# Optimization experiments

Hardware: AMD Instinct MI355X
Metric: run time of the kernel (lower is better)

Reference implementation:

```python
"""Hybrid bidirectional encoder trunk: DEPTH layers, each = sandwich-normed parallel
head-group token mixer (short gated conv | multi-scale pooling | 2-D Fourier |
chunked spatial-gating MLP) followed by a sandwich-normed SwiGLU FFN.

Inputs:  x (BATCH, SEQ, D_MODEL) float32, plus per-layer stacked parameters.
Output:  (BATCH, SEQ, D_MODEL)
"""
import jax, jax.numpy as jnp
from jax import lax

D_MODEL = 1024
BATCH = 8
SEQ = 8192
DEPTH = 2

MIX_WIDTH = D_MODEL
N_MIXERS = 4
GROUP_WIDTH = MIX_WIDTH // N_MIXERS
HEAD_DIM = 64
HEADS_PER_GROUP = GROUP_WIDTH // HEAD_DIM
CONV_WIDTH = 3
POOL_WINDOWS = (2, 4, 8, 16)
POOL_CH = GROUP_WIDTH // len(POOL_WINDOWS)
CHUNK = 128
D_FF = -(-8 * D_MODEL // (3 * 256)) * 256
N_PROJ_SLICES = 7
PROJ_WIDTH = N_PROJ_SLICES * GROUP_WIDTH
EPS = 1e-6


def rmsnorm(x, g):
    xf = x.astype(jnp.float32)
    y = xf * lax.rsqrt(jnp.mean(xf * xf, axis=-1, keepdims=True) + EPS)
    return (y * g.astype(jnp.float32)).astype(x.dtype)


def layernorm_noaffine(x):
    xf = x.astype(jnp.float32)
    mu = jnp.mean(xf, axis=-1, keepdims=True)
    xc = xf - mu
    y = xc * lax.rsqrt(jnp.mean(xc * xc, axis=-1, keepdims=True) + EPS)
    return y.astype(x.dtype)


def short_conv(z, w):
    zp = jnp.pad(z, ((0, 0), (1, 1), (0, 0)))
    return zp[:, :-2] * w[0] + zp[:, 1:-1] * w[1] + zp[:, 2:] * w[2]


def multiscale_pool(p, pool_w, pool_scale):
    B, S, _ = p.shape
    pf = p.astype(jnp.float32)
    cs = jnp.concatenate([jnp.zeros_like(pf[:, :1]), jnp.cumsum(pf, axis=1)], axis=1)
    t = jnp.arange(S)
    outs = []
    for g, w in enumerate(POOL_WINDOWS):
        lo = jnp.clip(t - w // 2, 0, S)
        hi = jnp.clip(t + w // 2, 0, S)
        sl = slice(g * POOL_CH, (g + 1) * POOL_CH)
        csg = cs[..., sl]
        cnt = (hi - lo).astype(jnp.float32)[None, :, None]
        mean = (jnp.take(csg, hi, axis=1) - jnp.take(csg, lo, axis=1)) / cnt
        outs.append(mean - pf[..., sl])
    d = jnp.stack(outs, axis=2).astype(p.dtype)
    y = jnp.einsum("bsgc,gcd->bsgd", d, pool_w).reshape(B, S, GROUP_WIDTH)
    return y * pool_scale


def fourier_mix(f, fourier_w):
    B, S, _ = f.shape
    fh = f.astype(jnp.float32).reshape(B, S, HEADS_PER_GROUP, HEAD_DIM)
    spec = jnp.fft.fft2(fh, axes=(1, 3), norm="ortho").real.astype(f.dtype)
    return jnp.einsum("bshc,hcd->bshd", spec, fourier_w).reshape(B, S, GROUP_WIDTH)


def spatial_gate(u, v, spatial_w, spatial_b):
    B, S, _ = u.shape
    n = S // CHUNK
    vh = layernorm_noaffine(v.reshape(B, S, HEADS_PER_GROUP, HEAD_DIM))
    vh = vh.reshape(B, n, CHUNK, HEADS_PER_GROUP, HEAD_DIM)
    s = jnp.einsum("hpq,bnqhc->bnphc", spatial_w, vh) + spatial_b.T[None, None, :, :, None]
    return u * s.reshape(B, S, GROUP_WIDTH)


def hybrid_mixer(h, w_in, conv_w, pool_w, pool_scale, fourier_w, spatial_w, spatial_b,
                 group_norm_gain, w_out):
    B, S, _ = h.shape
    proj = h @ w_in
    b_gate, c_gate, z, p, f, u, v = jnp.split(proj, N_PROJ_SLICES, axis=-1)
    y_conv = b_gate * short_conv(c_gate * z, conv_w)
    y_pool = multiscale_pool(p, pool_w, pool_scale)
    y_four = fourier_mix(f, fourier_w)
    y_gmlp = spatial_gate(u, v, spatial_w, spatial_b)
    y = jnp.stack([y_conv, y_pool, y_four, y_gmlp], axis=2)
    y = rmsnorm(y, group_norm_gain.reshape(N_MIXERS, GROUP_WIDTH)).reshape(B, S, MIX_WIDTH)
    return y @ w_out


def swiglu(h, w_gate, w_up, w_down):
    return (jax.nn.silu(h @ w_gate) * (h @ w_up)) @ w_down


def setup_inputs(seed: int = 0) -> dict:
    key = jax.random.key(seed)
    ks = jax.random.split(key, 17)

    def nrm(k, shape, scale):
        return jax.random.normal(k, shape, jnp.float32) * scale

    def gain(k, shape):
        return 1.0 + nrm(k, shape, 0.05)

    return {
        "x": nrm(ks[0], (BATCH, SEQ, D_MODEL), 1.0),
        "pre_mix_gain": gain(ks[1], (DEPTH, D_MODEL)),
        "post_mix_gain": gain(ks[2], (DEPTH, D_MODEL)),
        "pre_ffn_gain": gain(ks[3], (DEPTH, D_MODEL)),
        "post_ffn_gain": gain(ks[4], (DEPTH, D_MODEL)),
        "w_in": nrm(ks[5], (DEPTH, D_MODEL, PROJ_WIDTH), D_MODEL ** -0.5),
        "conv_w": nrm(ks[6], (DEPTH, CONV_WIDTH, GROUP_WIDTH), CONV_WIDTH ** -0.5),
        "pool_w": nrm(ks[7], (DEPTH, len(POOL_WINDOWS), POOL_CH, POOL_CH), POOL_CH ** -0.5),
        "pool_scale": gain(ks[8], (DEPTH, GROUP_WIDTH)),
        "fourier_w": nrm(ks[9], (DEPTH, HEADS_PER_GROUP, HEAD_DIM, HEAD_DIM), HEAD_DIM ** -0.5),
        "spatial_w": nrm(ks[10], (DEPTH, HEADS_PER_GROUP, CHUNK, CHUNK), CHUNK ** -0.5),
        "spatial_b": 1.0 + nrm(ks[11], (DEPTH, HEADS_PER_GROUP, CHUNK), 0.02),
        "group_norm_gain": gain(ks[12], (DEPTH, MIX_WIDTH)),
        "w_out": nrm(ks[13], (DEPTH, MIX_WIDTH, D_MODEL), MIX_WIDTH ** -0.5),
        "w_gate": nrm(ks[14], (DEPTH, D_MODEL, D_FF), D_MODEL ** -0.5),
        "w_up": nrm(ks[15], (DEPTH, D_MODEL, D_FF), D_MODEL ** -0.5),
        "w_down": nrm(ks[16], (DEPTH, D_FF, D_MODEL), D_FF ** -0.5),
    }


def reference(x, pre_mix_gain, post_mix_gain, pre_ffn_gain, post_ffn_gain, w_in, conv_w,
              pool_w, pool_scale, fourier_w, spatial_w, spatial_b, group_norm_gain, w_out,
              w_gate, w_up, w_down):
    for l in range(DEPTH):
        h = rmsnorm(x, pre_mix_gain[l])
        m = hybrid_mixer(h, w_in[l], conv_w[l], pool_w[l], pool_scale[l], fourier_w[l],
                         spatial_w[l], spatial_b[l], group_norm_gain[l], w_out[l])
        x = x + rmsnorm(m, post_mix_gain[l])
        h = rmsnorm(x, pre_ffn_gain[l])
        f = swiglu(h, w_gate[l], w_up[l], w_down[l])
        x = x + rmsnorm(f, post_ffn_gain[l])
    return x
```

## Files before the change

### kernel.hip

```cpp
#include <hip/hip_runtime.h>
#include <hip/hip_cooperative_groups.h>
#include <cstdio>
#include <cstdint>
namespace cg = cooperative_groups;
#ifndef DUPSTORE
#define DUPSTORE 0
#endif
namespace pg8 {
#define PG8_LAS __attribute__((address_space(3)))
typedef unsigned short bf16_t;
typedef short bf16x8 __attribute__((ext_vector_type(8)));
typedef float f32x4 __attribute__((ext_vector_type(4)));
typedef unsigned u32x4 __attribute__((ext_vector_type(4)));
constexpr int BM = 256, BK = 64, HALF = 128, HTB = HALF * BK * 2  , STAGE_BYTES = 8 * HTB, NXCD = 8, WGM = 8;

__host__ __device__ __forceinline__ int lds_byte(int r, int c) { const int st = (r >> 4) * 2 + (c >> 5), rr = r & 15, cc = c & 31, ob = rr * 64 + cc * 2; return st * 1024 + (ob ^ (((ob >> 9) & 1) << 5)); }
__host__ __device__ __forceinline__ void stage_rc(int b, int& R, int& C) { const int st = b / 1024, sb = b % 1024, swz = sb ^ (((sb >> 9) & 1) << 5); R = (st >> 1) * 16 + swz / 64; C = (st & 1) * 32 + (swz % 64) / 2; }
__host__ __device__ __forceinline__ int perm32(int rho) { const int n = rho >> 4, i = rho & 15; return 8 * (i >> 2) + 4 * n + (i & 3); }

struct Unit { int pm, pn; };
struct Gemm { const bf16_t* A; const bf16_t* Bt; int M, N, K; };

struct StaticOrder {
    int nM, nN, nwg, G, c;
    __host__ __device__ void init(int M, int N, int G_, int c_) { nM = M / BM; nN = N / BM; nwg = nM * nN; G = G_; c = c_; }
    __host__ __device__ bool next(int i, Unit& u) const {
        const long L = (long)i * G + c; if (L >= nwg) return false;
        int wgid = (int)L; { const int q = nwg / NXCD, r = nwg % NXCD, xcd = wgid % NXCD, off = wgid / NXCD; wgid = (xcd < r ? xcd * (q + 1) : r * (q + 1) + (xcd - r) * q) + off; }
        const int nig = WGM * nN, gid = wgid / nig, fm = gid * WGM, gsz = (nM - fm) < WGM ? (nM - fm) : WGM;
        u.pm = fm + ((wgid % nig) % gsz); u.pn = (wgid % nig) / gsz; return true;
    }
    __device__ __forceinline__ void a_ready(const Unit&) const {}
    __device__ __forceinline__ void done(const Unit&) const {}
};

__device__ __forceinline__ unsigned cvt_pk_bf16(float lo, float hi) { unsigned r; asm volatile("v_cvt_pk_bf16_f32 %0, %1, %2" : "=v"(r) : "v"(lo), "v"(hi)); return r; }
typedef unsigned u32x2 __attribute__((ext_vector_type(2)));
struct EpiPlain {
    static constexpr bool PERM = true, AFTER_DRAIN = false, BREMAP = true;
    bf16_t* O; int ldc; const float* rs; PG8_LAS unsigned char* xl;
    static constexpr bool HAS_RS = true;
    __device__ __forceinline__ void load_rs(const Unit& u, int wr, int fr, float (&rsv)[8]) const {
#pragma unroll
        for (int i = 0; i < 8; ++i) rsv[i] = rs[u.pm * BM + wr * 64 + fr + (i >> 2) * HALF + (i & 3) * 16]; }
    __device__ __forceinline__ void operator()(const f32x4 (&acc)[2][2][4][2], const Unit& u, int wr, int wc, int fr, int fq, const float (&rsv)[8]) const {
        PG8_LAS unsigned char* wl = xl + (wr * 4 + wc) * 2304; const int lane = fq * 16 + fr, rr = lane >> 3, cc = lane & 7;
#pragma unroll
        for (int ai = 0; ai < 2; ++ai)
#pragma unroll
            for (int m = 0; m < 4; ++m) { const float sc = rsv[ai * 4 + m];
#pragma unroll
                for (int bj = 0; bj < 2; ++bj) { const f32x4 v0 = acc[ai][bj][m][0] * sc, v1 = acc[ai][bj][m][1] * sc;
                    u32x4 w; w.x = cvt_pk_bf16(v0[0], v0[1]); w.y = cvt_pk_bf16(v0[2], v0[3]); w.z = cvt_pk_bf16(v1[0], v1[1]); w.w = cvt_pk_bf16(v1[2], v1[3]);
                    *(PG8_LAS u32x4*)(wl + fr * 144 + bj * 64 + fq * 16) = w; }
                asm volatile("s_waitcnt lgkmcnt(0)" ::: "memory");
                const u32x4 r0 = *(const PG8_LAS u32x4*)(wl + rr * 144 + cc * 16), r1 = *(const PG8_LAS u32x4*)(wl + (rr + 8) * 144 + cc * 16);
                bf16_t* gp = O + (size_t)(u.pm * BM + ai * HALF + wr * 64 + m * 16 + rr) * ldc + u.pn * BM + wc * 64 + cc * 8;
                __builtin_nontemporal_store(r0, (u32x4*)gp); __builtin_nontemporal_store(r1, (u32x4*)(gp + (size_t)8 * ldc));
                asm volatile("s_waitcnt lgkmcnt(0)" ::: "memory");
            }
    }
};
struct EpiSS {
    static constexpr bool PERM = true, AFTER_DRAIN = false, BREMAP = false;
    bf16_t* O; int ldc; float* ss;
    static constexpr bool HAS_RS = false;
    __device__ __forceinline__ void operator()(const f32x4 (&acc)[2][2][4][2], const Unit& u, int wr, int wc, int fr, int fq, const float (&rsv)[8]) const {
        const int row0 = u.pm * BM + wr * 64 + fr; const int col0 = u.pn * BM + wc * 32 + 8 * fq;
#pragma unroll
        for (int ai = 0; ai < 2; ++ai)
#pragma unroll
            for (int m = 0; m < 4; ++m) { const int row = row0 + ai * HALF + m * 16; bf16_t* rowp = O + (size_t)row * ldc + col0; float s = 0.f;
#pragma unroll
                for (int bj = 0; bj < 2; ++bj) { const f32x4 v0 = acc[ai][bj][m][0], v1 = acc[ai][bj][m][1];
                    s += (v0[0] * v0[0] + v0[1] * v0[1]) + (v0[2] * v0[2] + v0[3] * v0[3]) + (v1[0] * v1[0] + v1[1] * v1[1]) + (v1[2] * v1[2] + v1[3] * v1[3]);
                    u32x4 w; w.x = cvt_pk_bf16(v0[0], v0[1]); w.y = cvt_pk_bf16(v0[2], v0[3]); w.z = cvt_pk_bf16(v1[0], v1[1]); w.w = cvt_pk_bf16(v1[2], v1[3]);
                    *(u32x4*)(rowp + bj * HALF) = w; }
                s += __shfl_xor(s, 16); s += __shfl_xor(s, 32);
                if (fq == 0) ss[(size_t)row * 16 + u.pn * 4 + wc] = s; }
    }
};
struct EpiSwiGLU {
    static constexpr bool PERM = true, AFTER_DRAIN = false, BREMAP = false;
    bf16_t* O; int ldc; const float* rs; PG8_LAS unsigned char* xl;
    static __device__ __forceinline__ float sg(float g, float up) { return g * __builtin_amdgcn_rcpf(1.0f + __expf(-g)) * up; }
    static constexpr bool HAS_RS = true;
    __device__ __forceinline__ void load_rs(const Unit& u, int wr, int fr, float (&rsv)[8]) const {
#pragma unroll
        for (int i = 0; i < 8; ++i) rsv[i] = rs[u.pm * BM + wr * 64 + fr + (i >> 2) * HALF + (i & 3) * 16]; }
    __device__ __forceinline__ void operator()(const f32x4 (&acc)[2][2][4][2], const Unit& u, int wr, int wc, int fr, int fq, const float (&rsv)[8]) const {
        const int lane = fq * 16 + fr, rrow = 4 * wc + (lane >> 4), rcol = lane & 15;
#pragma unroll
        for (int ai = 0; ai < 2; ++ai)
#pragma unroll
            for (int m = 0; m < 4; ++m) { const float sc = rsv[ai * 4 + m]; PG8_LAS unsigned char* tb_ = xl + ((ai * 4 + m) & 1) * 8704 + wr * 4352;
                const float ce = -1.4426950408889634f * sc, s2 = sc * sc;
                const f32x4 ga = acc[ai][0][m][0], gb = acc[ai][0][m][1];
                const f32x4 ta = ga * acc[ai][1][m][0] * s2, tb = gb * acc[ai][1][m][1] * s2, xa = ga * ce, xb = gb * ce;
                f32x4 ra, rb;
#pragma unroll
                for (int e = 0; e < 4; ++e) { ra[e] = __builtin_amdgcn_rcpf(1.0f + __builtin_amdgcn_exp2f(xa[e])); rb[e] = __builtin_amdgcn_rcpf(1.0f + __builtin_amdgcn_exp2f(xb[e])); }
                const f32x4 oa = ta * ra, ob = tb * rb;
                u32x4 w; w.x = cvt_pk_bf16(oa[0], oa[1]); w.y = cvt_pk_bf16(oa[2], oa[3]); w.z = cvt_pk_bf16(ob[0], ob[1]); w.w = cvt_pk_bf16(ob[2], ob[3]);
                *(PG8_LAS u32x4*)(tb_ + fr * 272 + wc * 64 + fq * 16) = w;
                asm volatile("s_waitcnt lgkmcnt(0)" ::: "memory"); __builtin_amdgcn_s_barrier(); asm volatile("" ::: "memory");
                const u32x4 r = *(const PG8_LAS u32x4*)(tb_ + rrow * 272 + rcol * 16);
                __builtin_nontemporal_store(r, (u32x4*)(O + (size_t)(u.pm * BM + ai * HALF + wr * 64 + m * 16 + rrow) * ldc + u.pn * HALF + rcol * 8)); }
        asm volatile("s_waitcnt lgkmcnt(0)" ::: "memory");
    }
};

struct EpiFused {
    static constexpr bool PERM = true, AFTER_DRAIN = false, HAS_RS = false, BREMAP = false;
    bf16_t* XB; const float* gain; unsigned* xs; unsigned* part2; float* rs; unsigned* cnt1; unsigned* cnt2; float* out; int last; PG8_LAS unsigned char* xl;
    __device__ __forceinline__ void operator()(const f32x4 (&acc)[2][2][4][2], const Unit& u, int wr, int wc, int fr_, int fq_, const float (&rsv)[8]) const {
        int fr = fr_, fq = fq_; asm volatile("" : "+v"(fr), "+v"(fq));
        const int wid = wr * 4 + wc, lane = fq * 16 + fr;
        PG8_LAS float* P = (PG8_LAS float*)xl; PG8_LAS float* S = (PG8_LAS float*)(xl + 4096); PG8_LAS unsigned* flag = (PG8_LAS unsigned*)(xl + 5120);
#pragma unroll
        for (int ai = 0; ai < 2; ++ai)
#pragma unroll
            for (int m = 0; m < 4; ++m) { float s = 0.f;
#pragma unroll
                for (int bj = 0; bj < 2; ++bj)
#pragma unroll
                    for (int n = 0; n < 2; ++n) { const f32x4 v = acc[ai][bj][m][n]; s += (v[0] * v[0] + v[1] * v[1]) + (v[2] * v[2] + v[3] * v[3]); }
                s += __shfl_xor(s, 16); s += __shfl_xor(s, 32);
                if (fq == 0) P[(ai * HALF + wr * 64 + m * 16 + fr) * 4 + wc] = s; }
        asm volatile("s_waitcnt lgkmcnt(0)" ::: "memory"); __builtin_amdgcn_s_barrier(); asm volatile("" ::: "memory");
        const int prow = (wid & 3) * 64 + lane; const size_t slot = ((size_t)u.pm * BM + prow) * 4;
        if (wid < 4) { const float tp = (P[prow * 4 + 0] + P[prow * 4 + 1]) + (P[prow * 4 + 2] + P[prow * 4 + 3]);
            __hip_atomic_store(xs + slot + u.pn, __float_as_uint(tp), __ATOMIC_RELAXED, __HIP_MEMORY_SCOPE_AGENT); }
        asm volatile("s_waitcnt vmcnt(0)" ::: "memory");
        if (wid < 4 && lane == 0) __hip_atomic_fetch_add(cnt1 + 16 * u.pm, 1u, __ATOMIC_RELAXED, __HIP_MEMORY_SCOPE_AGENT);
        const int cb = u.pn * BM + wc * 32 + 8 * fq;
        u32x4 xw[2][4][2];
#pragma unroll
        for (int ai = 0; ai < 2; ++ai)
#pragma unroll
            for (int m = 0; m < 4; ++m)
#pragma unroll
                for (int bj = 0; bj < 2; ++bj) xw[ai][m][bj] = *(const u32x4*)(XB + ((size_t)u.pm * BM + ai * HALF + wr * 64 + m * 16 + fr) * 1024 + cb + bj * HALF);
        if (wid == 0) { unsigned sp = 0u;
            while (__hip_atomic_load(cnt1 + 16 * u.pm, __ATOMIC_RELAXED, __HIP_MEMORY_SCOPE_AGENT) < 16u) { __builtin_amdgcn_s_sleep(2); if (++sp > (1u << 20)) break; }
            __builtin_amdgcn_fence(__ATOMIC_ACQUIRE, "agent"); }
        asm volatile("s_waitcnt vmcnt(0) lgkmcnt(0)" ::: "memory"); __builtin_amdgcn_s_barrier(); asm volatile("" ::: "memory");
        if (wid < 4) { float t = 0.f;
#pragma unroll
            for (int k = 0; k < 4; ++k) t += __uint_as_float(__hip_atomic_load(xs + slot + k, __ATOMIC_RELAXED, __HIP_MEMORY_SCOPE_AGENT));
            S[prow] = rsqrtf(t * (1.0f / 1024.0f) + 1e-6f); }
        asm volatile("s_waitcnt vmcnt(0) lgkmcnt(0)" ::: "memory"); __builtin_amdgcn_s_barrier(); asm volatile("" ::: "memory");
        f32x4 g[2][2];
#pragma unroll
        for (int bj = 0; bj < 2; ++bj) { g[bj][0] = *(const f32x4*)(gain + cb + bj * HALF); g[bj][1] = *(const f32x4*)(gain + cb + bj * HALF + 4); }
#pragma unroll
        for (int ai = 0; ai < 2; ++ai)
#pragma unroll
            for (int m = 0; m < 4; ++m) { const int rl = ai * HALF + wr * 64 + m * 16 + fr; const size_t grow = (size_t)u.pm * BM + rl; const float rsm = S[rl]; float s2 = 0.f;
#pragma unroll
                for (int bj = 0; bj < 2; ++bj) { bf16_t* xp = XB + grow * 1024 + cb + bj * HALF; const u32x4 xq = xw[ai][m][bj];
                    const f32x4 a0 = acc[ai][bj][m][0] * rsm * g[bj][0], a1 = acc[ai][bj][m][1] * rsm * g[bj][1];
                    f32x4 v0, v1; v0[0] = __uint_as_float(xq.x << 16) + a0[0]; v0[1] = __uint_as_float(xq.x & 0xffff0000u) + a0[1]; v0[2] = __uint_as_float(xq.y << 16) + a0[2]; v0[3] = __uint_as_float(xq.y & 0xffff0000u) + a0[3];
                    v1[0] = __uint_as_float(xq.z << 16) + a1[0]; v1[1] = __uint_as_float(xq.z & 0xffff0000u) + a1[1]; v1[2] = __uint_as_float(xq.w << 16) + a1[2]; v1[3] = __uint_as_float(xq.w & 0xffff0000u) + a1[3];
                    s2 += (v0[0] * v0[0] + v0[1] * v0[1]) + (v0[2] * v0[2] + v0[3] * v0[3]) + (v1[0] * v1[0] + v1[1] * v1[1]) + (v1[2] * v1[2] + v1[3] * v1[3]);
                    if (!last) { u32x4 w; w.x = cvt_pk_bf16(v0[0], v0[1]); w.y = cvt_pk_bf16(v0[2], v0[3]); w.z = cvt_pk_bf16(v1[0], v1[1]); w.w = cvt_pk_bf16(v1[2], v1[3]); __builtin_nontemporal_store(w, (u32x4*)xp); }
                    else { float* op = out + grow * 1024 + cb + bj * HALF; __builtin_nontemporal_store(v0, (f32x4*)op); __builtin_nontemporal_store(v1, (f32x4*)(op + 4)); } }
                s2 += __shfl_xor(s2, 16); s2 += __shfl_xor(s2, 32);
                if (fq == 0) P[rl * 4 + wc] = s2;
                }
        if (!last) {
            asm volatile("s_waitcnt lgkmcnt(0)" ::: "memory"); __builtin_amdgcn_s_barrier(); asm volatile("" ::: "memory");
            if (wid < 4) { const float tp = (P[prow * 4 + 0] + P[prow * 4 + 1]) + (P[prow * 4 + 2] + P[prow * 4 + 3]);
                __hip_atomic_store(part2 + slot + u.pn, __float_as_uint(tp), __ATOMIC_RELAXED, __HIP_MEMORY_SCOPE_AGENT); }
            asm volatile("s_waitcnt vmcnt(0) lgkmcnt(0)" ::: "memory"); __builtin_amdgcn_s_barrier(); asm volatile("" ::: "memory");
            if (wid == 0) { unsigned old = 0u; if (lane == 0) old = __hip_atomic_fetch_add(cnt2 + 16 * u.pm, 1u, __ATOMIC_RELAXED, __HIP_MEMORY_SCOPE_AGENT);
                old = (unsigned)__builtin_amdgcn_readfirstlane((int)old);
                if (old == 3u) __builtin_amdgcn_fence(__ATOMIC_ACQUIRE, "agent");
                if (lane == 0) flag[0] = (old == 3u) ? 1u : 0u; }
            asm volatile("s_waitcnt vmcnt(0) lgkmcnt(0)" ::: "memory"); __builtin_amdgcn_s_barrier(); asm volatile("" ::: "memory");
            if (flag[0] != 0u && wid < 4) { float t = 0.f;
#pragma unroll
                for (int k = 0; k < 4; ++k) t += __uint_as_float(__hip_atomic_load(part2 + slot + k, __ATOMIC_RELAXED, __HIP_MEMORY_SCOPE_AGENT));
                rs[(size_t)u.pm * BM + prow] = rsqrtf(t * (1.0f / 1024.0f) + 1e-6f); }
        }
    }
};

template <class Epi, class Sched, bool ALIGN_EPI = false, bool SP2 = false>
__device__ __forceinline__ void gemm_phase(PG8_LAS unsigned char* lds, const Gemm g, const Sched& S, const Epi& E) {
    int tid_ = threadIdx.x; asm volatile("" : "+v"(tid_));
    const int tid = tid_, wid = __builtin_amdgcn_readfirstlane(tid >> 6), lane = tid & 63, wr = wid >> 2, wc = wid & 3, fr = lane & 15, fq = lane >> 4;
    const int K = g.K, nt = K / BK;
    unsigned voffA[2], voffB[2];
#pragma unroll
    for (int i = 0; i < 2; ++i) { int R, C; stage_rc(tid * 16 + i * 8192, R, C); const int Rb = Epi::BREMAP ? (64 * (R >> 5) + perm32(R & 31)) : (Epi::PERM ? ((R & ~31) + perm32(R & 31)) : R);
        voffA[i] = (unsigned)(R * K + C) * 2u; voffB[i] = (unsigned)(Rb * K + C) * 2u; }
    const size_t kstep = (size_t)(BK * 2);
    const size_t hstep = (size_t)HALF * K * 2;
    const size_t hstepB = Epi::BREMAP ? (size_t)32 * K * 2 : hstep;
    const size_t tstep = 2 * hstep;
    const unsigned ldsw = (unsigned)wid * 1024u;
    const int aoff = lds_byte(wr * 64 + fr, fq * 8), boff = lds_byte(wc * 32 + fr, fq * 8);
#define PG8_SA(b, h) (((b) * 2 + (h)) * HTB)
#define PG8_SB(b, h) ((4 + (b) * 2 + (h)) * HTB)
#define PG8_STAGE(bufoff, gbase, voff) do { _Pragma("unroll") for (int _i = 0; _i < 2; ++_i) \
        __builtin_amdgcn_global_load_lds((const unsigned*)((const char*)(gbase) + (voff)[_i]), (PG8_LAS unsigned*)(lds + (bufoff) + ldsw + _i * 8192), 16, 0, 0); } while (0)
#define PG8_LDA(dst, b, h) do { _Pragma("unroll") for (int m = 0; m < 4; ++m) _Pragma("unroll") for (int k = 0; k < 2; ++k) dst[m][k] = *(const PG8_LAS bf16x8*)(lds + PG8_SA(b, h) + aoff + m * 2048 + k * 1024); } while (0)
#define PG8_LDB(dst, b, h) do { _Pragma("unroll") for (int n = 0; n < 2; ++n) _Pragma("unroll") for (int k = 0; k < 2; ++k) dst[n][k] = *(const PG8_LAS bf16x8*)(lds + PG8_SB(b, h) + boff + n * 2048 + k * 1024); } while (0)
#define PG8_MMA(ai, bj, At, Bt) do { __builtin_amdgcn_s_setprio(1); _Pragma("unroll") for (int m = 0; m < 4; ++m) _Pragma("unroll") for (int n = 0; n < 2; ++n) _Pragma("unroll") for (int k = 0; k < 2; ++k) \
        acc[ai][bj][m][n] = __builtin_amdgcn_mfma_f32_16x16x32_bf16(Bt[n][k], At[m][k], acc[ai][bj][m][n], 0, 0, 0); __builtin_amdgcn_s_setprio(0); } while (0)
#define PG8_WAIT_V(n) asm volatile("s_waitcnt vmcnt(" #n ")" ::: "memory")
#define PG8_WAIT_L(n) asm volatile("s_waitcnt lgkmcnt(" #n ")" ::: "memory")
#define PG8_BAR __builtin_amdgcn_s_barrier()
#define PG8_SCHED __builtin_amdgcn_sched_barrier(0)
    Unit cur, nxt; int ui = 0;
    if (!S.next(0, cur)) return;
    f32x4 acc[2][2][4][2];
#pragma unroll
    for (int a = 0; a < 2; ++a)
#pragma unroll
        for (int b = 0; b < 2; ++b)
#pragma unroll
            for (int m = 0; m < 4; ++m)
#pragma unroll
                for (int n = 0; n < 2; ++n) acc[a][b][m][n] = (f32x4){0.f, 0.f, 0.f, 0.f};
    bf16x8 At[4][2], B0[2][2], B1[2][2]; float rsv[8];
#pragma unroll
    for (int i = 0; i < 8; ++i) rsv[i] = 1.0f;
    const char* cA = (const char*)g.A + (size_t)cur.pm * tstep; const char* cB = (const char*)g.Bt + (size_t)cur.pn * tstep;
    S.a_ready(cur);
    if constexpr (SP2) {
        PG8_STAGE(PG8_SB(0, 0), cB, voffB); PG8_STAGE(PG8_SB(0, 1), cB + hstepB, voffB); PG8_STAGE(PG8_SA(0, 0), cA, voffA); PG8_STAGE(PG8_SA(0, 1), cA + hstep, voffA);
        if (wr == 1) PG8_BAR;
        PG8_WAIT_V(2); PG8_BAR;
        PG8_STAGE(PG8_SB(1, 0), cB + kstep, voffB); PG8_STAGE(PG8_SA(1, 0), cA + kstep, voffA); PG8_STAGE(PG8_SB(1, 1), cB + hstepB + kstep, voffB);
        PG8_WAIT_V(6); PG8_BAR;
    } else {
        PG8_STAGE(PG8_SB(0, 0), cB, voffB); PG8_STAGE(PG8_SA(0, 0), cA, voffA); PG8_STAGE(PG8_SB(0, 1), cB + hstepB, voffB); PG8_STAGE(PG8_SA(0, 1), cA + hstep, voffA);
        if (wr == 1) PG8_BAR;
        PG8_WAIT_V(4); PG8_BAR;
        PG8_STAGE(PG8_SB(1, 0), cB + kstep, voffB); PG8_STAGE(PG8_SA(1, 0), cA + kstep, voffA); PG8_STAGE(PG8_SB(1, 1), cB + hstepB + kstep, voffB);
        PG8_WAIT_V(6); PG8_BAR;
    }
    for (;;) {
        const bool has_next = S.next(ui + 1, nxt);
        const char* nA = has_next ? (const char*)g.A + (size_t)nxt.pm * tstep : cA; const char* nB = has_next ? (const char*)g.Bt + (size_t)nxt.pn * tstep : cB;
        for (int t = 0; t < nt; t += 2) {
            const bool last = (t == nt - 2);
            const char* a1 = cA + (size_t)(t + 1) * kstep;
            const char* a2 = last ? nA : cA + (size_t)(t + 2) * kstep; const char* b2 = last ? nB : cB + (size_t)(t + 2) * kstep;
            const char* a3 = a2 + kstep; const char* b3 = b2 + kstep;
            if (last && has_next) S.a_ready(nxt);
            if constexpr (Epi::HAS_RS) { if (last) E.load_rs(cur, wr, fr, rsv); }
            if constexpr (SP2) {
            PG8_LDB(B0, 0, 0); PG8_LDB(B1, 0, 1); PG8_SCHED; PG8_LDA(At, 0, 0); PG8_STAGE(PG8_SA(1, 1), a1 + hstep, voffA);
            PG8_WAIT_V(8); PG8_WAIT_L(0); PG8_BAR; PG8_MMA(0, 0, At, B0); PG8_MMA(0, 1, At, B1); PG8_BAR; PG8_SCHED;
            PG8_LDA(At, 0, 1); PG8_STAGE(PG8_SB(0, 0), b2, voffB); PG8_STAGE(PG8_SB(0, 1), b2 + hstepB, voffB); PG8_STAGE(PG8_SA(0, 0), a2, voffA);
            PG8_WAIT_V(8); PG8_WAIT_L(0); PG8_BAR; PG8_MMA(1, 0, At, B0); PG8_MMA(1, 1, At, B1); PG8_BAR; PG8_SCHED;
            PG8_LDB(B0, 1, 0); PG8_LDB(B1, 1, 1); PG8_SCHED; PG8_LDA(At, 1, 0); PG8_STAGE(PG8_SA(0, 1), a2 + hstep, voffA);
            PG8_WAIT_V(8); PG8_WAIT_L(0); PG8_BAR; PG8_MMA(0, 0, At, B0); PG8_MMA(0, 1, At, B1); PG8_BAR; PG8_SCHED;
            PG8_LDA(At, 1, 1); PG8_STAGE(PG8_SB(1, 0), b3, voffB); PG8_STAGE(PG8_SB(1, 1), b3 + hstepB, voffB); PG8_STAGE(PG8_SA(1, 0), a3, voffA);
            PG8_WAIT_V(8); PG8_WAIT_L(0); PG8_BAR; PG8_MMA(1, 0, At, B0); PG8_MMA(1, 1, At, B1); PG8_BAR; PG8_SCHED;
            } else {
            PG8_LDB(B0, 0, 0); PG8_SCHED; PG8_LDA(At, 0, 0); PG8_STAGE(PG8_SA(1, 1), a1 + hstep, voffA);
            PG8_WAIT_L(8); PG8_BAR; PG8_WAIT_L(0); PG8_MMA(0, 0, At, B0); PG8_BAR; PG8_SCHED;
            PG8_LDB(B1, 0, 1); PG8_STAGE(PG8_SB(0, 0), b2, voffB);
            PG8_BAR; PG8_WAIT_L(0); PG8_MMA(0, 1, At, B1); PG8_BAR;
            PG8_LDA(At, 0, 1); PG8_STAGE(PG8_SA(0, 0), a2, voffA);
            PG8_BAR; PG8_WAIT_L(0); PG8_MMA(1, 0, At, B0); PG8_BAR; PG8_SCHED;
            PG8_STAGE(PG8_SB(0, 1), b2 + hstepB, voffB);
            PG8_WAIT_V(6); PG8_BAR; PG8_MMA(1, 1, At, B1); PG8_BAR;
            PG8_LDB(B0, 1, 0); PG8_SCHED; PG8_LDA(At, 1, 0); PG8_STAGE(PG8_SA(0, 1), a2 + hstep, voffA);
            PG8_WAIT_L(8); PG8_BAR; PG8_WAIT_L(0); PG8_MMA(0, 0, At, B0); PG8_BAR; PG8_SCHED;
            PG8_LDB(B1, 1, 1); PG8_STAGE(PG8_SB(1, 0), b3, voffB);
            PG8_BAR; PG8_WAIT_L(0); PG8_MMA(0, 1, At, B1); PG8_BAR;
            PG8_LDA(At, 1, 1); PG8_STAGE(PG8_SA(1, 0), a3, voffA);
            PG8_BAR; PG8_WAIT_L(0); PG8_MMA(1, 0, At, B0); PG8_BAR; PG8_SCHED;
            PG8_STAGE(PG8_SB(1, 1), b3 + hstepB, voffB);
            PG8_WAIT_V(6); PG8_BAR; PG8_MMA(1, 1, At, B1); PG8_BAR;
            }
        }
        if constexpr (ALIGN_EPI) { if (wr == 0) PG8_BAR; }
        if constexpr (!Epi::AFTER_DRAIN) { E(acc, cur, wr, wc, fr, fq, rsv); S.done(cur); }
        if (!has_next) break;
#pragma unroll
        for (int a = 0; a < 2; ++a)
#pragma unroll
            for (int b = 0; b < 2; ++b)
#pragma unroll
                for (int m = 0; m < 4; ++m)
#pragma unroll
                    for (int n = 0; n < 2; ++n) acc[a][b][m][n] = (f32x4){0.f, 0.f, 0.f, 0.f};
        cur = nxt; cA = nA; cB = nB; ++ui;
        if constexpr (ALIGN_EPI) { if (wr == 1) PG8_BAR; }
    }
    PG8_WAIT_V(0);
    if constexpr (!ALIGN_EPI) { if (wr == 0) PG8_BAR; }
    PG8_BAR;
    if constexpr (Epi::AFTER_DRAIN) { E.fused(acc, cur, wr, wc, fr, fq, lds, wid, lane); S.done(cur); }
#undef PG8_SA
#undef PG8_SB
#undef PG8_STAGE
#undef PG8_LDA
#undef PG8_LDB
#undef PG8_MMA
#undef PG8_WAIT_V
#undef PG8_WAIT_L
#undef PG8_BAR
#undef PG8_SCHED
}
}
constexpr int NWAVES = 8, NTHR = 512;
constexpr int BATCH = 8, SEQ = 8192, DM = 1024, MTOK = BATCH * SEQ, PROJ = 1792, FF = 2816, NGU = 2 * FF, DEPTH = 2;
constexpr float EPS = 1e-6f;
constexpr size_t MiB = 1u << 20, KiB = 1024;
constexpr size_t WS_CTL = 0, WS_TAB = 1 * MiB, WS_W = 4 * MiB, WS_HB = 64 * MiB, WS_PROJ = 192 * MiB, WS_Y = 416 * MiB, WS_ACT = 192 * MiB, WS_MB = 544 * MiB,
                 WS_H = 672 * MiB, WS_A = 736 * MiB, WS_SS = 770 * MiB, WS_RS = 774 * MiB, WS_XS = 775 * MiB, WS_P2 = 776 * MiB, WS_END = 777 * MiB;
constexpr int CW_CNT = 4096, CW_CNT_SET = 4096, CW_WORDS = CW_CNT + 8 * CW_CNT_SET;
constexpr size_t TAB_TT = 0, TAB_TW = 64 * KiB, TAB_L = 128 * KiB, TAB_LSTRIDE = 512 * KiB, TAB_POOLT = 0, TAB_FWT = 32 * KiB, TAB_SPW = 64 * KiB;
constexpr size_t W_LSTRIDE = 22 * MiB, W_IN = 0, W_OUT = 3 * MiB + 512 * KiB, W_GU = 5 * MiB + 512 * KiB, W_DN = 16 * MiB + 512 * KiB;
static_assert(WS_PROJ + (size_t)MTOK * PROJ * 2 == WS_Y && WS_ACT + (size_t)MTOK * FF * 2 == WS_MB && WS_W + DEPTH * W_LSTRIDE <= WS_HB, "ws map");
constexpr int LDS_BYTES = 149568;
constexpr int NPHASE = 1 + 9 * DEPTH;
#ifndef M1_REP
#define M1_REP 0
#endif
#ifndef FUSE_E
#define FUSE_E 1
#endif
#ifndef MK_SINGLE
#define MK_SINGLE 1
#endif

#define LAS __attribute__((address_space(3)))
typedef unsigned short bf16;
typedef unsigned u32x4 __attribute__((ext_vector_type(4)));
typedef unsigned u32x2 __attribute__((ext_vector_type(2)));
typedef float f32x4 __attribute__((ext_vector_type(4)));
typedef float f32x2 __attribute__((ext_vector_type(2)));
typedef short bf16x8 __attribute__((ext_vector_type(8)));

__device__ __forceinline__ unsigned f2bf(float f) { unsigned u = __float_as_uint(f); return (u + 0x7fffu + ((u >> 16) & 1u)) >> 16; }
__device__ __forceinline__ unsigned pk2(float lo, float hi) { return pg8::cvt_pk_bf16(lo, hi); }
__device__ __forceinline__ float bf_lo(unsigned w) { return __uint_as_float(w << 16); }
__device__ __forceinline__ float bf_hi(unsigned w) { return __uint_as_float(w & 0xffff0000u); }
__device__ __forceinline__ void unpack8(const u32x4 w, float (&f)[8]) { f[0] = bf_lo(w.x); f[1] = bf_hi(w.x); f[2] = bf_lo(w.y); f[3] = bf_hi(w.y); f[4] = bf_lo(w.z); f[5] = bf_hi(w.z); f[6] = bf_lo(w.w); f[7] = bf_hi(w.w); }
__device__ __forceinline__ u32x4 pack8(const float (&f)[8]) { u32x4 w; w.x = pk2(f[0], f[1]); w.y = pk2(f[2], f[3]); w.z = pk2(f[4], f[5]); w.w = pk2(f[6], f[7]); return w; }
__device__ __forceinline__ float wave_sum(float v) {
#pragma unroll
    for (int o = 1; o < 64; o <<= 1) v += __shfl_xor(v, o);
    return v;
}
#define MFMA16(a, b, c) __builtin_amdgcn_mfma_f32_16x16x32_bf16((a), (b), (c), 0, 0, 0)

struct Args { const float* in[17]; float* out; unsigned char* ws; int ph_lo, ph_hi; };
// ... 417 lines not shown
__device__ __forceinline__ unsigned xb_xcc_id() { return (unsigned)__builtin_amdgcn_s_getreg((3 << 11) | 20) & 0xFu; }
#define XB_SPIN(cond, bar) do { unsigned _sp = 0; while (cond) { __builtin_amdgcn_s_sleep(1); \
    if ((++_sp & 255u) == 0u) { if (xb_ld(&(bar)[XB_TMO])) break; if (_sp > XB_SPIN_CAP) { atomicAdd(&(bar)[XB_TMO], 1u); break; } } } } while (0)

struct XcdBarrier {
    unsigned* bar; unsigned x;
    volatile LAS unsigned* st;
};

__device__ __forceinline__ XcdBarrier xcd_barrier_post(unsigned* bar, volatile LAS unsigned* st) {
    XcdBarrier b; b.bar = bar; b.x = xb_xcc_id(); b.st = st;
    if (threadIdx.x == 0) (void)xb_add(&bar[XB_XCNT(b.x)], 1u);
    return b;
}
__device__ __forceinline__ void xcd_barrier_complete(unsigned* bar, unsigned x, unsigned& nloc, unsigned& nx) {
    const unsigned G = gridDim.x * gridDim.y * gridDim.z;
    unsigned sum, cnt, mine, sp = 0u;
    for (;;) {
        sum = 0u; cnt = 0u; mine = 0u;
#pragma unroll
        for (unsigned j = 0; j < 16; ++j) { const unsigned c = xb_ld(&bar[XB_XCNT(j)]); sum += c; cnt += (c > 0u) ? 1u : 0u; mine = (j == x) ? c : mine; }
        if (sum == G) break;
        __builtin_amdgcn_s_sleep(1);
        if ((++sp & 255u) == 0u) { if (xb_ld(&bar[XB_TMO])) break; if (sp > XB_SPIN_CAP) { atomicAdd(&bar[XB_TMO], 1u); break; } }
    }
    nloc = mine > 0u ? mine : 1u; nx = cnt > 0u ? cnt : 1u;
}

__device__ __forceinline__ void xcd_barrier(const XcdBarrier& b) {
    asm volatile("s_waitcnt vmcnt(0)" ::: "memory");
    __syncthreads();
    if (threadIdx.x == 0) {
        unsigned* bar = b.bar;
        __builtin_amdgcn_s_waitcnt(0);
        unsigned nloc = b.st[0], nx = b.st[1];
        if (nloc == 0u) { xcd_barrier_complete(bar, b.x, nloc, nx); b.st[0] = nloc; b.st[1] = nx; }
        const unsigned old = xb_add(&bar[XB_XSUB(b.x)], 1u);
        const unsigned gen = old / nloc;
        if (old + 1u == (gen + 1u) * nloc) {
            __builtin_amdgcn_fence(__ATOMIC_RELEASE, "agent");
            asm volatile("s_waitcnt vmcnt(0)" ::: "memory");
            const unsigned og = xb_add(&bar[XB_TOP], 1u);
            const unsigned tg = og / nx;
            if (og + 1u == (tg + 1u) * nx) xb_add(&bar[XB_TOPGEN], 1u);
            else XB_SPIN(xb_ld(&bar[XB_TOPGEN]) == tg, bar);
            __builtin_amdgcn_fence(__ATOMIC_ACQUIRE, "agent");
            xb_add(&bar[XB_XGEN(b.x)], 1u);
            asm volatile("s_waitcnt vmcnt(0)" ::: "memory");
        } else {
            XB_SPIN(xb_ld(&bar[XB_XGEN(b.x)]) == gen, bar);
            __builtin_amdgcn_fence(__ATOMIC_ACQUIRE, "agent");
            asm volatile("s_waitcnt vmcnt(0)" ::: "memory");
        }
    }
    __syncthreads();
}

__global__ void __launch_bounds__(NTHR, 2) mk_fwd(Args args) {
    extern __shared__ __attribute__((aligned(16))) unsigned char lds_raw[];
#define MKCTX() Ctx F; { int t_ = threadIdx.x; asm volatile("" : "+v"(t_)); int b_ = blockIdx.x, g_ = gridDim.x; asm volatile("" : "+s"(b_), "+s"(g_)); \
        F.lds = (LAS unsigned char*)lds_raw; F.tid = t_; F.lane = t_ & 63; F.wave = __builtin_amdgcn_readfirstlane(t_ >> 6); F.G = g_; F.bid = b_; F.ws = args.ws; }
    const int lo = args.ph_lo, hi = args.ph_hi;
#define IN(k) (lo <= (k) && (k) < hi)
#ifndef PH_MASK
#define PH_MASK 0x3ff
#endif
#define EN(b) ((PH_MASK >> (b)) & 1)
#ifndef REP_MASK
#define REP_MASK 0
#endif
#define REPS(b) (1 + ((REP_MASK >> (b)) & 1))
#define SEAM(k) do { if (IN(k) && IN((k) + 1)) xcd_barrier(bar); } while (0)
#define WSP(T, off) ((T*)(args.ws + (off)))
    unsigned* const barw = (unsigned*)(args.ws + WS_CTL);
    volatile LAS unsigned* const bst = (volatile LAS unsigned*)((LAS unsigned char*)lds_raw + 149552);
    if (threadIdx.x < 2) bst[threadIdx.x] = 0u;
    if (IN(0) && blockIdx.x == 0) for (int i = threadIdx.x; i < CW_WORDS; i += NTHR) __hip_atomic_store(barw + i, 0u, RLX_AGENT);
    if (IN(0) && EN(9)) for (int rep_ = 0; rep_ < REPS(9); ++rep_) { MKCTX(); p_prologue(F, args); }
    XcdBarrier bar; bar.bar = barw; bar.x = 0; bar.st = bst;
    if (IN(0) && IN(1)) { cg::this_grid().sync(); bar = xcd_barrier_post(barw, bst); }
#pragma unroll 1
    for (int l = 0; l < DEPTH; ++l) {
        const int pb = 1 + 9 * l;
        if (IN(pb + 0) && EN(0)) for (int rep_ = 0; rep_ < REPS(0); ++rep_) { MKCTX(); pg8::Gemm g{WSP(const bf16, WS_HB), WSP(const bf16, WS_W + (size_t)l * W_LSTRIDE + W_IN), MTOK, PROJ, DM}; pg8::StaticOrder S; S.init(MTOK, PROJ, F.G, F.bid); pg8::EpiPlain E{WSP(bf16, WS_PROJ), PROJ, WSP(const float, WS_RS), F.lds + 131072};
            pg8::gemm_phase<pg8::EpiPlain, pg8::StaticOrder, true, true>(F.lds, g, S, E); }
        SEAM(pb + 0);
        if (IN(pb + 1) && EN(1)) for (int rep_ = 0; rep_ < REPS(1); ++rep_) {
            for (int r_ = 0; r_ < 1 + (M1_REP & 1); ++r_) { MKCTX(); p_mix_conv(F, args, l); }
            for (int r_ = 0; r_ < 1 + ((M1_REP >> 1) & 1); ++r_) { MKCTX(); p_mix_f1(F); }
            for (int r_ = 0; r_ < 1 + ((M1_REP >> 2) & 1); ++r_) { MKCTX(); p_mix_pool(F, l); }
            __syncthreads();
            for (int r_ = 0; r_ < 1 + ((M1_REP >> 3) & 1); ++r_) { MKCTX(); p_mix_gmlp(F, args, l); } }
        SEAM(pb + 1);
        if (IN(pb + 2) && EN(2)) for (int rep_ = 0; rep_ < REPS(2); ++rep_) { MKCTX(); p_fft(F); }
        SEAM(pb + 2);
        if (IN(pb + 3) && EN(3)) for (int rep_ = 0; rep_ < REPS(3); ++rep_) { MKCTX(); p_fourier_out(F, l); }
        SEAM(pb + 3);
        if (IN(pb + 4) && EN(4)) for (int rep_ = 0; rep_ < REPS(4); ++rep_) { MKCTX(); pg8::Gemm g{WSP(const bf16, WS_Y), WSP(const bf16, WS_W + (size_t)l * W_LSTRIDE + W_OUT), MTOK, DM, DM}; pg8::StaticOrder S; S.init(MTOK, DM, F.G, F.bid);
#if FUSE_E
            pg8::EpiFused E{WSP(bf16, WS_HB), args.in[2] + l * DM, WSP(unsigned, WS_XS), WSP(unsigned, WS_P2), WSP(float, WS_RS), barw + CW_CNT + (4 * l + 0) * CW_CNT_SET, barw + CW_CNT + (4 * l + 1) * CW_CNT_SET, args.out, 0, F.lds + 131072};
            pg8::gemm_phase<pg8::EpiFused, pg8::StaticOrder, true, true>(F.lds, g, S, E); }
#else
            pg8::EpiSS E{WSP(bf16, WS_MB), DM, WSP(float, WS_SS)};
            pg8::gemm_phase<pg8::EpiSS, pg8::StaticOrder, true, true>(F.lds, g, S, E); }
#endif
        SEAM(pb + 4);
#if !FUSE_E
        if (IN(pb + 5) && EN(5)) for (int rep_ = 0; rep_ < REPS(5); ++rep_) { MKCTX(); p_residual(F, args.out, args.in[2] + l * DM, false); }
        SEAM(pb + 5);
#endif
        if (IN(pb + 6) && EN(6)) for (int rep_ = 0; rep_ < REPS(6); ++rep_) { MKCTX(); pg8::Gemm g{WSP(const bf16, WS_HB), WSP(const bf16, WS_W + (size_t)l * W_LSTRIDE + W_GU), MTOK, NGU, DM}; pg8::StaticOrder S; S.init(MTOK, NGU, F.G, F.bid); pg8::EpiSwiGLU E{WSP(bf16, WS_ACT), FF, WSP(const float, WS_RS), F.lds + 131072};
            pg8::gemm_phase<pg8::EpiSwiGLU, pg8::StaticOrder, true, true>(F.lds, g, S, E); }
        SEAM(pb + 6);
        if (IN(pb + 7) && EN(7)) for (int rep_ = 0; rep_ < REPS(7); ++rep_) { MKCTX(); pg8::Gemm g{WSP(const bf16, WS_ACT), WSP(const bf16, WS_W + (size_t)l * W_LSTRIDE + W_DN), MTOK, DM, FF}; pg8::StaticOrder S; S.init(MTOK, DM, F.G, F.bid);
#if FUSE_E
            pg8::EpiFused E{WSP(bf16, WS_HB), args.in[4] + l * DM, WSP(unsigned, WS_XS), WSP(unsigned, WS_P2), WSP(float, WS_RS), barw + CW_CNT + (4 * l + 2) * CW_CNT_SET, barw + CW_CNT + (4 * l + 3) * CW_CNT_SET, args.out, (l + 1 == DEPTH) ? 1 : 0, F.lds + 131072};
            pg8::gemm_phase<pg8::EpiFused, pg8::StaticOrder, true, true>(F.lds, g, S, E); }
#else
            pg8::EpiSS E{WSP(bf16, WS_MB), DM, WSP(float, WS_SS)};
            pg8::gemm_phase<pg8::EpiSS, pg8::StaticOrder, true, true>(F.lds, g, S, E); }
#endif
#if FUSE_E
        if (l + 1 < DEPTH) SEAM(pb + 7);
#else
        SEAM(pb + 7);
        if (IN(pb + 8) && EN(8)) for (int rep_ = 0; rep_ < REPS(8); ++rep_) { MKCTX(); p_residual(F, args.out, args.in[4] + l * DM, l + 1 == DEPTH); }
        SEAM(pb + 8);
#endif
    }
#undef IN
#undef SEAM
#undef WSP
}

extern "C" void kernel_launch(void* const* d_in, const int* in_sizes, int n_in, void* d_out, int out_size, void* d_ws, size_t ws_size, hipStream_t stream) {
    static int grid = 0;
    if (grid == 0) {
        if (n_in != 17 || in_sizes[0] != MTOK * DM || out_size != MTOK * DM || ws_size < WS_END) { fprintf(stderr, "kernel_launch: unexpected shapes (n_in %d, in0 %d, out %d, ws %zu)\n", n_in, n_in > 0 ? in_sizes[0] : -1, out_size, ws_size); grid = -1; return; }
        int dev = 0, cus = 0, per_cu = 0;
        if (hipGetDevice(&dev) != hipSuccess || hipDeviceGetAttribute(&cus, hipDeviceAttributeMultiprocessorCount, dev) != hipSuccess) { grid = -1; return; }
        if (hipFuncSetAttribute((const void*)mk_fwd, hipFuncAttributeMaxDynamicSharedMemorySize, LDS_BYTES) != hipSuccess) { fprintf(stderr, "kernel_launch: hipFuncSetAttribute failed\n"); grid = -1; return; }
        if (hipOccupancyMaxActiveBlocksPerMultiprocessor(&per_cu, (const void*)mk_fwd, NTHR, LDS_BYTES) != hipSuccess || per_cu < 1) { fprintf(stderr, "kernel_launch: occupancy query says %d\n", per_cu); per_cu = 1; }
        (void)hipGetLastError();
        grid = cus * 1;
        fprintf(stderr, "kernel_launch: grid %d (cus %d, per_cu %d)\n", grid, cus, per_cu);
    }
    if (grid < 0) return;
    Args a{};
    for (int i = 0; i < 17; ++i) a.in[i] = (const float*)d_in[i];
    a.out = (float*)d_out; a.ws = (unsigned char*)d_ws;
#if MK_SINGLE
    a.ph_lo = 0; a.ph_hi = NPHASE;
    void* kargs[] = {&a};
    hipError_t e = hipLaunchCooperativeKernel((const void*)mk_fwd, dim3(grid), dim3(NTHR), kargs, LDS_BYTES, stream);
    if (e != hipSuccess) fprintf(stderr, "kernel_launch: cooperative launch failed: %s (grid %d)\n", hipGetErrorString(e), grid);
#else
    for (int ph = 0; ph < NPHASE; ++ph) { a.ph_lo = ph; a.ph_hi = ph + 1; hipLaunchKernelGGL(mk_fwd, dim3(grid), dim3(NTHR), LDS_BYTES, stream, a); }
#endif
}
```

Baseline: 3.226 ms.

## Store SwiGLU activations in blocked tile layout for down-projection GEMM

The SwiGLU epilogue now writes each 256x128 output tile directly to global memory in a blocked layout of 32-column k-slices, dropping the LDS transpose and per-fragment barriers. The down-projection GEMM gets a layA flag that computes A addresses and k/half strides for this blocked layout. The goal is to remove epilogue LDS round-trips and barriers, and to make both the epilogue stores and the later A loads contiguous. The cost is a special layout that only the down-projection knows how to read, plus extra address selection inside the GEMM hot loop.

Result: faster. 3.162 ms, median of 2 (-2.0%).

```diff
diff --git a/kernel.hip b/kernel.hip
--- a/kernel.hip
+++ b/kernel.hip
@@ -19,7 +19,7 @@
 __host__ __device__ __forceinline__ int perm32(int rho) { const int n = rho >> 4, i = rho & 15; return 8 * (i >> 2) + 4 * n + (i & 3); }
 
 struct Unit { int pm, pn; };
-struct Gemm { const bf16_t* A; const bf16_t* Bt; int M, N, K; };
+struct Gemm { const bf16_t* A; const bf16_t* Bt; int M, N, K; int layA; };
 
 struct StaticOrder {
     int nM, nN, nwg, G, c;
@@ -82,18 +82,19 @@
 };
 struct EpiSwiGLU {
     static constexpr bool PERM = true, AFTER_DRAIN = false, BREMAP = false;
-    bf16_t* O; int ldc; const float* rs; PG8_LAS unsigned char* xl;
+    bf16_t* O; int ldc; const float* rs;
     static __device__ __forceinline__ float sg(float g, float up) { return g * __builtin_amdgcn_rcpf(1.0f + __expf(-g)) * up; }
     static constexpr bool HAS_RS = true;
     __device__ __forceinline__ void load_rs(const Unit& u, int wr, int fr, float (&rsv)[8]) const {
 #pragma unroll
         for (int i = 0; i < 8; ++i) rsv[i] = rs[u.pm * BM + wr * 64 + fr + (i >> 2) * HALF + (i & 3) * 16]; }
     __device__ __forceinline__ void operator()(const f32x4 (&acc)[2][2][4][2], const Unit& u, int wr, int wc, int fr, int fq, const float (&rsv)[8]) const {
-        const int lane = fq * 16 + fr, rrow = 4 * wc + (lane >> 4), rcol = lane & 15;
+        const int row0 = u.pm * BM + wr * 64 + fr; const int col0 = u.pn * HALF + wc * 32 + 8 * fq;
 #pragma unroll
         for (int ai = 0; ai < 2; ++ai)
 #pragma unroll
-            for (int m = 0; m < 4; ++m) { const float sc = rsv[ai * 4 + m]; PG8_LAS unsigned char* tb_ = xl + ((ai * 4 + m) & 1) * 8704 + wr * 4352;
+            for (int m = 0; m < 4; ++m) { bf16_t* rowp = O + ((size_t)(u.pm * (ldc / HALF) + u.pn) << 15) + (size_t)(wc * 256 + wr * 64 + fr + ai * HALF + m * 16) * 32 + 8 * fq;
+                const float sc = rsv[ai * 4 + m];
                 const float ce = -1.4426950408889634f * sc, s2 = sc * sc;
                 const f32x4 ga = acc[ai][0][m][0], gb = acc[ai][0][m][1];
                 const f32x4 ta = ga * acc[ai][1][m][0] * s2, tb = gb * acc[ai][1][m][1] * s2, xa = ga * ce, xb = gb * ce;
@@ -102,11 +103,7 @@
                 for (int e = 0; e < 4; ++e) { ra[e] = __builtin_amdgcn_rcpf(1.0f + __builtin_amdgcn_exp2f(xa[e])); rb[e] = __builtin_amdgcn_rcpf(1.0f + __builtin_amdgcn_exp2f(xb[e])); }
                 const f32x4 oa = ta * ra, ob = tb * rb;
                 u32x4 w; w.x = cvt_pk_bf16(oa[0], oa[1]); w.y = cvt_pk_bf16(oa[2], oa[3]); w.z = cvt_pk_bf16(ob[0], ob[1]); w.w = cvt_pk_bf16(ob[2], ob[3]);
-                *(PG8_LAS u32x4*)(tb_ + fr * 272 + wc * 64 + fq * 16) = w;
-                asm volatile("s_waitcnt lgkmcnt(0)" ::: "memory"); __builtin_amdgcn_s_barrier(); asm volatile("" ::: "memory");
-                const u32x4 r = *(const PG8_LAS u32x4*)(tb_ + rrow * 272 + rcol * 16);
-                __builtin_nontemporal_store(r, (u32x4*)(O + (size_t)(u.pm * BM + ai * HALF + wr * 64 + m * 16 + rrow) * ldc + u.pn * HALF + rcol * 8)); }
-        asm volatile("s_waitcnt lgkmcnt(0)" ::: "memory");
+                __builtin_nontemporal_store(w, (u32x4*)rowp); }
     }
 };
 
@@ -194,9 +191,10 @@
     unsigned voffA[2], voffB[2];
 #pragma unroll
     for (int i = 0; i < 2; ++i) { int R, C; stage_rc(tid * 16 + i * 8192, R, C); const int Rb = Epi::BREMAP ? (64 * (R >> 5) + perm32(R & 31)) : (Epi::PERM ? ((R & ~31) + perm32(R & 31)) : R);
-        voffA[i] = (unsigned)(R * K + C) * 2u; voffB[i] = (unsigned)(Rb * K + C) * 2u; }
+        voffA[i] = g.layA ? (unsigned)((((C >> 5) * 256 + R) * 32 + (C & 31)) * 2) : (unsigned)(R * K + C) * 2u; voffB[i] = (unsigned)(Rb * K + C) * 2u; }
     const size_t kstep = (size_t)(BK * 2);
     const size_t hstep = (size_t)HALF * K * 2;
+    const size_t hstepA = g.layA ? (size_t)HALF * 64 : hstep, kt1A = g.layA ? (size_t)32768 : kstep, kblkA = g.layA ? (size_t)65536 : 2 * kstep;
     const size_t hstepB = Epi::BREMAP ? (size_t)32 * K * 2 : hstep;
     const size_t tstep = 2 * hstep;
     const unsigned ldsw = (unsigned)wid * 1024u;
@@ -230,10 +228,10 @@
     const char* cA = (const char*)g.A + (size_t)cur.pm * tstep; const char* cB = (const char*)g.Bt + (size_t)cur.pn * tstep;
     S.a_ready(cur);
     if constexpr (SP2) {
-        PG8_STAGE(PG8_SB(0, 0), cB, voffB); PG8_STAGE(PG8_SB(0, 1), cB + hstepB, voffB); PG8_STAGE(PG8_SA(0, 0), cA, voffA); PG8_STAGE(PG8_SA(0, 1), cA + hstep, voffA);
+        PG8_STAGE(PG8_SB(0, 0), cB, voffB); PG8_STAGE(PG8_SB(0, 1), cB + hstepB, voffB); PG8_STAGE(PG8_SA(0, 0), cA, voffA); PG8_STAGE(PG8_SA(0, 1), cA + hstepA, voffA);
         if (wr == 1) PG8_BAR;
         PG8_WAIT_V(2); PG8_BAR;
-        PG8_STAGE(PG8_SB(1, 0), cB + kstep, voffB); PG8_STAGE(PG8_SA(1, 0), cA + kstep, voffA); PG8_STAGE(PG8_SB(1, 1), cB + hstepB + kstep, voffB);
+        PG8_STAGE(PG8_SB(1, 0), cB + kstep, voffB); PG8_STAGE(PG8_SA(1, 0), cA + kt1A, voffA); PG8_STAGE(PG8_SB(1, 1), cB + hstepB + kstep, voffB);
         PG8_WAIT_V(6); PG8_BAR;
     } else {
         PG8_STAGE(PG8_SB(0, 0), cB, voffB); PG8_STAGE(PG8_SA(0, 0), cA, voffA); PG8_STAGE(PG8_SB(0, 1), cB + hstepB, voffB); PG8_STAGE(PG8_SA(0, 1), cA + hstep, voffA);
@@ -247,22 +245,22 @@
         const char* nA = has_next ? (const char*)g.A + (size_t)nxt.pm * tstep : cA; const char* nB = has_next ? (const char*)g.Bt + (size_t)nxt.pn * tstep : cB;
         for (int t = 0; t < nt; t += 2) {
             const bool last = (t == nt - 2);
-            const char* a1 = cA + (size_t)(t + 1) * kstep;
-            const char* a2 = last ? nA : cA + (size_t)(t + 2) * kstep; const char* b2 = last ? nB : cB + (size_t)(t + 2) * kstep;
-            const char* a3 = a2 + kstep; const char* b3 = b2 + kstep;
+            const char* a1 = cA + (size_t)(t >> 1) * kblkA + kt1A;
+            const char* a2 = last ? nA : cA + (size_t)((t >> 1) + 1) * kblkA; const char* b2 = last ? nB : cB + (size_t)(t + 2) * kstep;
+            const char* a3 = a2 + kt1A; const char* b3 = b2 + kstep;
             if (last && has_next) S.a_ready(nxt);
             if constexpr (Epi::HAS_RS) { if (last) E.load_rs(cur, wr, fr, rsv); }
             if constexpr (SP2) {
-            PG8_LDB(B0, 0, 0); PG8_LDB(B1, 0, 1); PG8_SCHED; PG8_LDA(At, 0, 0); PG8_STAGE(PG8_SA(1, 1), a1 + hstep, voffA);
+            PG8_LDB(B0, 0, 0); PG8_LDB(B1, 0, 1); PG8_SCHED; PG8_LDA(At, 0, 0); PG8_STAGE(PG8_SA(1, 1), a1 + hstepA, voffA);
             PG8_WAIT_V(8); PG8_WAIT_L(0); PG8_BAR; PG8_MMA(0, 0, At, B0); PG8_MMA(0, 1, At, B1); PG8_BAR; PG8_SCHED;
             PG8_LDA(At, 0, 1); PG8_STAGE(PG8_SB(0, 0), b2, voffB); PG8_STAGE(PG8_SB(0, 1), b2 + hstepB, voffB); PG8_STAGE(PG8_SA(0, 0), a2, voffA);
             PG8_WAIT_V(8); PG8_WAIT_L(0); PG8_BAR; PG8_MMA(1, 0, At, B0); PG8_MMA(1, 1, At, B1); PG8_BAR; PG8_SCHED;
-            PG8_LDB(B0, 1, 0); PG8_LDB(B1, 1, 1); PG8_SCHED; PG8_LDA(At, 1, 0); PG8_STAGE(PG8_SA(0, 1), a2 + hstep, voffA);
+            PG8_LDB(B0, 1, 0); PG8_LDB(B1, 1, 1); PG8_SCHED; PG8_LDA(At, 1, 0); PG8_STAGE(PG8_SA(0, 1), a2 + hstepA, voffA);
             PG8_WAIT_V(8); PG8_WAIT_L(0); PG8_BAR; PG8_MMA(0, 0, At, B0); PG8_MMA(0, 1, At, B1); PG8_BAR; PG8_SCHED;
             PG8_LDA(At, 1, 1); PG8_STAGE(PG8_SB(1, 0), b3, voffB); PG8_STAGE(PG8_SB(1, 1), b3 + hstepB, voffB); PG8_STAGE(PG8_SA(1, 0), a3, voffA);
             PG8_WAIT_V(8); PG8_WAIT_L(0); PG8_BAR; PG8_MMA(1, 0, At, B0); PG8_MMA(1, 1, At, B1); PG8_BAR; PG8_SCHED;
             } else {
-            PG8_LDB(B0, 0, 0); PG8_SCHED; PG8_LDA(At, 0, 0); PG8_STAGE(PG8_SA(1, 1), a1 + hstep, voffA);
+            PG8_LDB(B0, 0, 0); PG8_SCHED; PG8_LDA(At, 0, 0); PG8_STAGE(PG8_SA(1, 1), a1 + hstepA, voffA);
             PG8_WAIT_L(8); PG8_BAR; PG8_WAIT_L(0); PG8_MMA(0, 0, At, B0); PG8_BAR; PG8_SCHED;
             PG8_LDB(B1, 0, 1); PG8_STAGE(PG8_SB(0, 0), b2, voffB);
             PG8_BAR; PG8_WAIT_L(0); PG8_MMA(0, 1, At, B1); PG8_BAR;
@@ -270,7 +268,7 @@
             PG8_BAR; PG8_WAIT_L(0); PG8_MMA(1, 0, At, B0); PG8_BAR; PG8_SCHED;
             PG8_STAGE(PG8_SB(0, 1), b2 + hstepB, voffB);
             PG8_WAIT_V(6); PG8_BAR; PG8_MMA(1, 1, At, B1); PG8_BAR;
-            PG8_LDB(B0, 1, 0); PG8_SCHED; PG8_LDA(At, 1, 0); PG8_STAGE(PG8_SA(0, 1), a2 + hstep, voffA);
+            PG8_LDB(B0, 1, 0); PG8_SCHED; PG8_LDA(At, 1, 0); PG8_STAGE(PG8_SA(0, 1), a2 + hstepA, voffA);
             PG8_WAIT_L(8); PG8_BAR; PG8_WAIT_L(0); PG8_MMA(0, 0, At, B0); PG8_BAR; PG8_SCHED;
             PG8_LDB(B1, 1, 1); PG8_STAGE(PG8_SB(1, 0), b3, voffB);
             PG8_BAR; PG8_WAIT_L(0); PG8_MMA(0, 1, At, B1); PG8_BAR;
@@ -854,7 +852,7 @@
 #pragma unroll 1
     for (int l = 0; l < DEPTH; ++l) {
         const int pb = 1 + 9 * l;
-        if (IN(pb + 0) && EN(0)) for (int rep_ = 0; rep_ < REPS(0); ++rep_) { MKCTX(); pg8::Gemm g{WSP(const bf16, WS_HB), WSP(const bf16, WS_W + (size_t)l * W_LSTRIDE + W_IN), MTOK, PROJ, DM}; pg8::StaticOrder S; S.init(MTOK, PROJ, F.G, F.bid); pg8::EpiPlain E{WSP(bf16, WS_PROJ), PROJ, WSP(const float, WS_RS), F.lds + 131072};
+        if (IN(pb + 0) && EN(0)) for (int rep_ = 0; rep_ < REPS(0); ++rep_) { MKCTX(); pg8::Gemm g{WSP(const bf16, WS_HB), WSP(const bf16, WS_W + (size_t)l * W_LSTRIDE + W_IN), MTOK, PROJ, DM, 0}; pg8::StaticOrder S; S.init(MTOK, PROJ, F.G, F.bid); pg8::EpiPlain E{WSP(bf16, WS_PROJ), PROJ, WSP(const float, WS_RS), F.lds + 131072};
             pg8::gemm_phase<pg8::EpiPlain, pg8::StaticOrder, true, true>(F.lds, g, S, E); }
         SEAM(pb + 0);
         if (IN(pb + 1) && EN(1)) for (int rep_ = 0; rep_ < REPS(1); ++rep_) {
@@ -868,7 +866,7 @@
         SEAM(pb + 2);
         if (IN(pb + 3) && EN(3)) for (int rep_ = 0; rep_ < REPS(3); ++rep_) { MKCTX(); p_fourier_out(F, l); }
         SEAM(pb + 3);
-        if (IN(pb + 4) && EN(4)) for (int rep_ = 0; rep_ < REPS(4); ++rep_) { MKCTX(); pg8::Gemm g{WSP(const bf16, WS_Y), WSP(const bf16, WS_W + (size_t)l * W_LSTRIDE + W_OUT), MTOK, DM, DM}; pg8::StaticOrder S; S.init(MTOK, DM, F.G, F.bid);
+        if (IN(pb + 4) && EN(4)) for (int rep_ = 0; rep_ < REPS(4); ++rep_) { MKCTX(); pg8::Gemm g{WSP(const bf16, WS_Y), WSP(const bf16, WS_W + (size_t)l * W_LSTRIDE + W_OUT), MTOK, DM, DM, 0}; pg8::StaticOrder S; S.init(MTOK, DM, F.G, F.bid);
 #if FUSE_E
             pg8::EpiFused E{WSP(bf16, WS_HB), args.in[2] + l * DM, WSP(unsigned, WS_XS), WSP(unsigned, WS_P2), WSP(float, WS_RS), barw + CW_CNT + (4 * l + 0) * CW_CNT_SET, barw + CW_CNT + (4 * l + 1) * CW_CNT_SET, args.out, 0, F.lds + 131072};
             pg8::gemm_phase<pg8::EpiFused, pg8::StaticOrder, true, true>(F.lds, g, S, E); }
@@ -881,10 +879,10 @@
         if (IN(pb + 5) && EN(5)) for (int rep_ = 0; rep_ < REPS(5); ++rep_) { MKCTX(); p_residual(F, args.out, args.in[2] + l * DM, false); }
         SEAM(pb + 5);
 #endif
-        if (IN(pb + 6) && EN(6)) for (int rep_ = 0; rep_ < REPS(6); ++rep_) { MKCTX(); pg8::Gemm g{WSP(const bf16, WS_HB), WSP(const bf16, WS_W + (size_t)l * W_LSTRIDE + W_GU), MTOK, NGU, DM}; pg8::StaticOrder S; S.init(MTOK, NGU, F.G, F.bid); pg8::EpiSwiGLU E{WSP(bf16, WS_ACT), FF, WSP(const float, WS_RS), F.lds + 131072};
+        if (IN(pb + 6) && EN(6)) for (int rep_ = 0; rep_ < REPS(6); ++rep_) { MKCTX(); pg8::Gemm g{WSP(const bf16, WS_HB), WSP(const bf16, WS_W + (size_t)l * W_LSTRIDE + W_GU), MTOK, NGU, DM, 0}; pg8::StaticOrder S; S.init(MTOK, NGU, F.G, F.bid); pg8::EpiSwiGLU E{WSP(bf16, WS_ACT), FF, WSP(const float, WS_RS)};
             pg8::gemm_phase<pg8::EpiSwiGLU, pg8::StaticOrder, true, true>(F.lds, g, S, E); }
         SEAM(pb + 6);
-        if (IN(pb + 7) && EN(7)) for (int rep_ = 0; rep_ < REPS(7); ++rep_) { MKCTX(); pg8::Gemm g{WSP(const bf16, WS_ACT), WSP(const bf16, WS_W + (size_t)l * W_LSTRIDE + W_DN), MTOK, DM, FF}; pg8::StaticOrder S; S.init(MTOK, DM, F.G, F.bid);
+        if (IN(pb + 7) && EN(7)) for (int rep_ = 0; rep_ < REPS(7); ++rep_) { MKCTX(); pg8::Gemm g{WSP(const bf16, WS_ACT), WSP(const bf16, WS_W + (size_t)l * W_LSTRIDE + W_DN), MTOK, DM, FF, 1}; pg8::StaticOrder S; S.init(MTOK, DM, F.G, F.bid);
 #if FUSE_E
             pg8::EpiFused E{WSP(bf16, WS_HB), args.in[4] + l * DM, WSP(unsigned, WS_XS), WSP(unsigned, WS_P2), WSP(float, WS_RS), barw + CW_CNT + (4 * l + 2) * CW_CNT_SET, barw + CW_CNT + (4 * l + 3) * CW_CNT_SET, args.out, (l + 1 == DEPTH) ? 1 : 0, F.lds + 131072};
             pg8::gemm_phase<pg8::EpiFused, pg8::StaticOrder, true, true>(F.lds, g, S, E); }
```
